# Kernel optimization log

Hardware: AMD Instinct MI355X
Metric: run time of the kernel (lower is better)

Reference implementation:

```python
import math
import jax
import jax.numpy as jnp
from jax import lax

D_MODEL = 2048
BATCH = 2
SEQ = 4096
DEPTH = 4

GRID_W = 64
CTX_LEN = 256
N_MIXERS = 3
N_MOD = 9
NORM_EPS = 1e-6
ROPE_THETA = 10000.0
NEG_INF = -1e30
D_FF = 5504
A_HEAD_DIM = 128
A_HEADS = D_MODEL // A_HEAD_DIM
A_KV_HEADS = 4
A_GROUP = A_HEADS // A_KV_HEADS
A_Q_WIDTH = A_HEADS * A_HEAD_DIM
A_KV_WIDTH = A_KV_HEADS * A_HEAD_DIM
A_WINDOW = 128
A_BLOCK = 128
B_CHUNK = 128
B_WIDTH = 3 * D_MODEL
B_GROUPS = 8
B_GROUP_W = B_WIDTH // B_GROUPS
C_HEAD_DIM = 128
C_HEADS = D_MODEL // (2 * C_HEAD_DIM)
C_WIDTH = C_HEADS * 2 * C_HEAD_DIM
C_BLOCK = 128

N_A = len(range(0, DEPTH, N_MIXERS))
N_B = len(range(1, DEPTH, N_MIXERS))
N_C = len(range(2, DEPTH, N_MIXERS))


def rms_norm(x, g, eps=NORM_EPS):
    xf = x.astype(jnp.float32)
    y = xf * lax.rsqrt(jnp.mean(xf * xf, axis=-1, keepdims=True) + eps)
    return (y * g.astype(jnp.float32)).astype(x.dtype)


def layer_norm(x, g, b, eps=NORM_EPS):
    xf = x.astype(jnp.float32)
    mu = jnp.mean(xf, axis=-1, keepdims=True)
    xc = xf - mu
    y = xc * lax.rsqrt(jnp.mean(xc * xc, axis=-1, keepdims=True) + eps)
    return (y * g.astype(jnp.float32) + b.astype(jnp.float32)).astype(x.dtype)


def axial_rope(n_tokens, head_dim):
    rows = n_tokens // GRID_W
    row = jnp.repeat(jnp.arange(rows, dtype=jnp.float32), GRID_W)
    col = jnp.tile(jnp.arange(GRID_W, dtype=jnp.float32), rows)
    axis_dim = head_dim // 2
    inv = ROPE_THETA ** (-jnp.arange(0, axis_dim, 2, dtype=jnp.float32) / axis_dim)
    ang = jnp.concatenate([row[:, None] * inv, col[:, None] * inv], axis=-1)
    return jnp.cos(ang), jnp.sin(ang)


def apply_rope(x, cos, sin):
    xr = x.reshape(*x.shape[:-1], -1, 2)
    x0, x1 = xr[..., 0], xr[..., 1]
    c = cos[:, None, :].astype(x.dtype)
    s = sin[:, None, :].astype(x.dtype)
    return jnp.stack([x0 * c - x1 * s, x0 * s + x1 * c], axis=-1).reshape(x.shape)


def swiglu(h, w_in, w_out):
    g, u = jnp.split(h @ w_in, 2, axis=-1)
    return (jax.nn.silu(g) * u) @ w_out


def _pre(t, g, m, s):
    return rms_norm(t, g[2 * s]) * (1 + m[:, :, 3 * s + 1]) + m[:, :, 3 * s]


def _post(y, g, m, s):
    return m[:, :, 3 * s + 2] * rms_norm(y, g[2 * s + 1])


def _band(t):
    b, s = t.shape[:2]
    nb = s // A_BLOCK
    tp = jnp.pad(t, ((0, 0), (A_BLOCK, A_BLOCK), (0, 0), (0, 0)))
    tp = tp.reshape(b, nb + 2, A_BLOCK, *t.shape[2:])
    return jnp.concatenate([tp[:, :-2], tp[:, 1:-1], tp[:, 2:]], axis=2)


def window_gqa(h, hc, w_in, w_out, sink, cos, sin, need_ctx):
    b, s, _ = h.shape
    L = hc.shape[1]
    nb = s // A_BLOCK
    scale = A_HEAD_DIM ** -0.5

    def proj(t):
        T = t.shape[1]
        q, k, v = jnp.split(t @ w_in, [A_Q_WIDTH, A_Q_WIDTH + A_KV_WIDTH], axis=-1)
        return (q.reshape(b, T, A_HEADS, A_HEAD_DIM),
                k.reshape(b, T, A_KV_HEADS, A_HEAD_DIM),
                v.reshape(b, T, A_KV_HEADS, A_HEAD_DIM))

    q, k, v = proj(h)
    qc, kc, vc = proj(hc)
    q = apply_rope(q, cos, sin)
    k = apply_rope(k, cos, sin)
    qb = q.reshape(b, nb, A_BLOCK, A_KV_HEADS, A_GROUP, A_HEAD_DIM)
    kb, vb = _band(k), _band(v)
    qpos = jnp.arange(nb)[:, None, None] * A_BLOCK + jnp.arange(A_BLOCK)[None, :, None]
    kpos = (jnp.arange(nb)[:, None, None] - 1) * A_BLOCK + jnp.arange(3 * A_BLOCK)[None, None, :]
    valid = (jnp.abs(kpos - qpos) <= A_WINDOW) & (kpos >= 0) & (kpos < s)
    s_band = jnp.einsum('bnqkgd,bnmkd->bnkgqm', qb, kb).astype(jnp.float32) * scale
    s_band = jnp.where(valid[None, :, None, None], s_band, NEG_INF)
    s_ctx = jnp.einsum('bnqkgd,blkd->bnkgql', qb, kc).astype(jnp.float32) * scale
    sink_l = jnp.broadcast_to(sink.reshape(A_KV_HEADS, A_GROUP, 1, 1).astype(jnp.float32), s_ctx.shape[:-1] + (1,))
    p = jax.nn.softmax(jnp.concatenate([sink_l, s_ctx, s_band], axis=-1), axis=-1).astype(v.dtype)
    o = (jnp.einsum('bnkgql,blkd->bnqkgd', p[..., 1:1 + L], vc)
         + jnp.einsum('bnkgqm,bnmkd->bnqkgd', p[..., 1 + L:], vb))
    y = o.reshape(b, s, A_Q_WIDTH) @ w_out
    yc = None
    if need_ctx:
        qg = qc.reshape(b, L, A_KV_HEADS, A_GROUP, A_HEAD_DIM)
        sc = jnp.einsum('blkgd,bmkd->bkglm', qg, kc).astype(jnp.float32) * scale
        sink_c = jnp.broadcast_to(sink.reshape(A_KV_HEADS, A_GROUP, 1, 1).astype(jnp.float32), sc.shape[:-1] + (1,))
        pc = jax.nn.softmax(jnp.concatenate([sink_c, sc], axis=-1), axis=-1)[..., 1:].astype(vc.dtype)
        oc = jnp.einsum('bkglm,bmkd->blkgd', pc, vc)
        yc = oc.reshape(b, L, A_Q_WIDTH) @ w_out
    return y, yc


def chunk_mlp(t, w_in, vn_g, vn_b, w_s, b_s, w_out):
    b, T, _ = t.shape
    u, v = jnp.split(jax.nn.gelu(t @ w_in), 2, axis=-1)
    v = layer_norm(v, vn_g, vn_b)
    v = v.reshape(b, T // B_CHUNK, B_CHUNK, B_GROUPS, B_GROUP_W)
    v = jnp.einsum('gpq,bnqgc->bnpgc', w_s, v) + b_s.T[:, :, None]
    return (u * v.reshape(b, T, B_WIDTH)) @ w_out


def diff_attn(h, hc, w_in, w_out, lq1, lk1, lq2, lk2, subln_g, lam_init, cos, sin, need_ctx):
    b, s, _ = h.shape
    L = hc.shape[1]
    nb = s // C_BLOCK
    scale = C_HEAD_DIM ** -0.5
    lam = (jnp.exp(jnp.sum(lq1.astype(jnp.float32) * lk1.astype(jnp.float32)))
           - jnp.exp(jnp.sum(lq2.astype(jnp.float32) * lk2.astype(jnp.float32))) + lam_init)

    def proj(t):
        T = t.shape[1]
        q, k, v = jnp.split(t @ w_in, 3, axis=-1)
        return (q.reshape(b, T, C_HEADS, 2, C_HEAD_DIM),
                k.reshape(b, T, C_HEADS, 2, C_HEAD_DIM),
                v.reshape(b, T, C_HEADS, 2 * C_HEAD_DIM))

    def rope2(t):
        return apply_rope(t.reshape(b, s, 2 * C_HEADS, C_HEAD_DIM), cos, sin).reshape(t.shape)

    def finish(o):
        o = rms_norm(o, subln_g) * (1 - lam_init)
        return o.reshape(o.shape[0], o.shape[1], C_WIDTH) @ w_out

    q, k, v = proj(h)
    qc, kc, vc = proj(hc)
    q, k = rope2(q), rope2(k)
    qblocks = jnp.moveaxis(q.reshape(b, nb, C_BLOCK, C_HEADS, 2, C_HEAD_DIM), 1, 0)

    def block(qb):
        s_ctx = jnp.einsum('bqhcd,bkhcd->bhcqk', qb, kc).astype(jnp.float32) * scale
        s_lat = jnp.einsum('bqhcd,bkhcd->bhcqk', qb, k).astype(jnp.float32) * scale
        p = jax.nn.softmax(jnp.concatenate([s_ctx, s_lat], axis=-1), axis=-1)
        a = (p[:, :, 0] - lam * p[:, :, 1]).astype(v.dtype)
        return (jnp.einsum('bhqk,bkhe->bqhe', a[..., :L], vc)
                + jnp.einsum('bhqk,bkhe->bqhe', a[..., L:], v))

    o = lax.map(block, qblocks)
    o = jnp.moveaxis(o, 0, 1).reshape(b, s, C_HEADS, 2 * C_HEAD_DIM)
    y = finish(o)
    yc = None
    if need_ctx:
        sc = jnp.einsum('bqhcd,bkhcd->bhcqk', qc, kc).astype(jnp.float32) * scale
        pc = jax.nn.softmax(sc, axis=-1)
        ac = (pc[:, :, 0] - lam * pc[:, :, 1]).astype(vc.dtype)
        yc = finish(jnp.einsum('bhqk,bkhe->bqhe', ac, vc))
    return y, yc


def setup_inputs(seed: int = 0) -> dict:
    key = jax.random.key(seed)
    ks = jax.random.split(key, 32)
    D = D_MODEL

    def nrm(k, shape, s):
        return jax.random.normal(k, shape, jnp.float32) * s

    return {
        'x': nrm(ks[0], (BATCH, SEQ, D), 1.0),
        'c': nrm(ks[1], (BATCH, D), 1.0),
        'ctx': nrm(ks[2], (BATCH, CTX_LEN, D), 1.0),
        'c_ctx': nrm(ks[3], (D,), 1.0),
        'ada_w': nrm(ks[4], (DEPTH, D, N_MOD * D), 0.5 * D ** -0.5),
        'ada_b': nrm(ks[5], (DEPTH, N_MOD * D), 0.01),
        'norm_g': 1.0 + nrm(ks[6], (DEPTH, 6, D), 0.02),
        'ffn_w_in': nrm(ks[7], (DEPTH, 2, D, 2 * D_FF), D ** -0.5),
        'ffn_w_out': nrm(ks[8], (DEPTH, 2, D_FF, D), D_FF ** -0.5),
        'a_w_in': nrm(ks[9], (N_A, D, A_Q_WIDTH + 2 * A_KV_WIDTH), D ** -0.5),
        'a_w_out': nrm(ks[10], (N_A, A_Q_WIDTH, D), A_Q_WIDTH ** -0.5),
        'a_sink': nrm(ks[11], (N_A, A_HEADS), 1.0),
        'b_w_in': nrm(ks[12], (N_B, D, 2 * B_WIDTH), D ** -0.5),
        'b_vnorm_g': 1.0 + nrm(ks[13], (N_B, B_WIDTH), 0.02),
        'b_vnorm_b': nrm(ks[14], (N_B, B_WIDTH), 0.02),
        'b_ws': nrm(ks[15], (N_B, B_GROUPS, B_CHUNK, B_CHUNK), B_CHUNK ** -0.5),
        'b_bs': 1.0 + nrm(ks[16], (N_B, B_GROUPS, B_CHUNK), 0.1),
        'b_w_out': nrm(ks[17], (N_B, B_WIDTH, D), B_WIDTH ** -0.5),
        'c_w_in': nrm(ks[18], (N_C, D, 3 * C_WIDTH), D ** -0.5),
        'c_w_out': nrm(ks[19], (N_C, C_WIDTH, D), C_WIDTH ** -0.5),
        'c_lq1': nrm(ks[20], (N_C, C_HEAD_DIM), 0.1),
        'c_lk1': nrm(ks[21], (N_C, C_HEAD_DIM), 0.1),
        'c_lq2': nrm(ks[22], (N_C, C_HEAD_DIM), 0.1),
        'c_lk2': nrm(ks[23], (N_C, C_HEAD_DIM), 0.1),
        'c_subln_g': 1.0 + nrm(ks[24], (N_C, 2 * C_HEAD_DIM), 0.02),
    }


def reference(x, c, ctx, c_ctx, ada_w, ada_b, norm_g, ffn_w_in, ffn_w_out,
              a_w_in, a_w_out, a_sink,
              b_w_in, b_vnorm_g, b_vnorm_b, b_ws, b_bs, b_w_out,
              c_w_in, c_w_out, c_lq1, c_lk1, c_lq2, c_lk2, c_subln_g):
    b, s, d = x.shape
    cos, sin = axial_rope(s, A_HEAD_DIM)
    for i in range(DEPTH):
        kind, j = i % N_MIXERS, i // N_MIXERS
        ctx_live = i < DEPTH - 1
        ctx_read = ctx_live or kind != 1
        g = norm_g[i]
        m = (jax.nn.silu(c) @ ada_w[i] + ada_b[i]).reshape(b, 1, N_MOD, d)
        x = x + 0.5 * _post(swiglu(_pre(x, g, m, 0), ffn_w_in[i, 0], ffn_w_out[i, 0]), g, m, 0)
        hc = None
        if ctx_read:
            mc = (jax.nn.silu(c_ctx) @ ada_w[i] + ada_b[i]).reshape(1, 1, N_MOD, d)
            ctx = ctx + 0.5 * _post(swiglu(_pre(ctx, g, mc, 0), ffn_w_in[i, 0], ffn_w_out[i, 0]), g, mc, 0)
            hc = _pre(ctx, g, mc, 1)
        h = _pre(x, g, m, 1)
        if kind == 0:
            y, yc = window_gqa(h, hc, a_w_in[j], a_w_out[j], a_sink[j], cos, sin, ctx_live)
        elif kind == 1:
            y = chunk_mlp(h, b_w_in[j], b_vnorm_g[j], b_vnorm_b[j], b_ws[j], b_bs[j], b_w_out[j])
            yc = chunk_mlp(hc, b_w_in[j], b_vnorm_g[j], b_vnorm_b[j], b_ws[j], b_bs[j], b_w_out[j]) if ctx_live else None
        else:
            lam_init = 0.8 - 0.6 * math.exp(-0.3 * i)
            y, yc = diff_attn(h, hc, c_w_in[j], c_w_out[j], c_lq1[j], c_lk1[j], c_lq2[j], c_lk2[j],
                              c_subln_g[j], lam_init, cos, sin, ctx_live)
        x = x + _post(y, g, m, 1)
# ... rest of the reference not shown
```

## Files before the change

kernel.hip:

```cpp
#include <hip/hip_runtime.h>
#include <cstdio>
#include <cstdint>
#include <cmath>

#ifndef MK_PER_PHASE
#define MK_PER_PHASE 0
#endif

namespace pg8 {
#define PG8_LAS __attribute__((address_space(3)))
typedef unsigned short bf16_t;
typedef short bf16x8 __attribute__((ext_vector_type(8)));
typedef float f32x4 __attribute__((ext_vector_type(4)));
typedef unsigned u32x4 __attribute__((ext_vector_type(4)));
__device__ __forceinline__ int opaque_tid() { int t = threadIdx.x; asm volatile("" : "+v"(t)); return t; }
constexpr int BM = 256, BK = 64, HALF = 128, HTB = HALF * BK * 2  , STAGE_BYTES = 8 * HTB, NXCD = 8, WGM = 8;

__host__ __device__ __forceinline__ int lds_byte(int r, int c) { const int st = (r >> 4) * 2 + (c >> 5), rr = r & 15, cc = c & 31, ob = rr * 64 + cc * 2; return st * 1024 + (ob ^ (((ob >> 9) & 1) << 5)); }
__host__ __device__ __forceinline__ void stage_rc(int b, int& R, int& C) { const int st = b / 1024, sb = b % 1024, swz = sb ^ (((sb >> 9) & 1) << 5); R = (st >> 1) * 16 + swz / 64; C = (st & 1) * 32 + (swz % 64) / 2; }
__host__ __device__ __forceinline__ int perm32(int rho) { const int n = rho >> 4, i = rho & 15; return 8 * (i >> 2) + 4 * n + (i & 3); }

struct Unit { int pm, pn; };
struct Gemm { const bf16_t* A; const bf16_t* Bt; int M, N, K, lda; };

struct StaticOrder {
    int nM, nN, nwg, G, c;
    __host__ __device__ void init(int M, int N, int G_, int c_) { nM = M / BM; nN = N / BM; nwg = nM * nN; G = G_; c = c_; }
// ... 363 lines not shown
#undef TROW
#undef SLOAD
#undef SWRITE
#undef SWAIT
#undef RESC
#undef WMASK
}
#undef KSWZ
#undef SBAR
}

constexpr int NWAVES = 8;
constexpr int DM = 2048, NBATCH = 2, SEQ = 4096, MLAT = NBATCH * SEQ, CTXL = 256, MCTX = NBATCH * CTXL, MALL = MLAT + MCTX;
constexpr int DFF = 5504, NFC1 = 2 * DFF, NLAYER = 4, NMODC = 9 * DM;
constexpr int A_N = 3072, B_N = 12288, B_W = 6144, C_N = 6144;
constexpr float EPS = 1e-6f;
constexpr size_t MiB = 1u << 20;
constexpr size_t WS_CTL = 0, CTL_BYTES = 2 * MiB;
constexpr size_t WS_MODT = 2 * MiB;
constexpr size_t WS_ROPE = 3 * MiB;
constexpr size_t WS_XC = 5 * MiB;
constexpr size_t WS_STATS = 9 * MiB;
constexpr size_t WS_BSW = 10 * MiB;
constexpr size_t WS_WFC1 = 11 * MiB;
constexpr size_t WS_WFC2 = WS_WFC1 + 344 * MiB;
constexpr size_t WS_WAIN = WS_WFC2 + 172 * MiB;
constexpr size_t WS_WAOUT = WS_WAIN + 24 * MiB;
constexpr size_t WS_WBIN = WS_WAOUT + 16 * MiB;
constexpr size_t WS_WBOUT = WS_WBIN + 48 * MiB;
constexpr size_t WS_WCIN = WS_WBOUT + 24 * MiB;
constexpr size_t WS_WCOUT = WS_WCIN + 24 * MiB;
constexpr size_t WS_H = WS_WCOUT + 8 * MiB;
constexpr size_t WS_HID = WS_H + 34 * MiB;
constexpr size_t WS_Y = WS_HID + 92 * MiB;
constexpr size_t WS_QKV = WS_Y + 68 * MiB;
constexpr size_t WS_AO = WS_QKV + 204 * MiB;
constexpr size_t WS_OC = WS_AO + 34 * MiB;
constexpr size_t WS_END = WS_OC + 136 * MiB;
static_assert((size_t)8 * NFC1 * DM * 2 <= 344 * MiB && (size_t)8 * DM * DFF * 2 <= 172 * MiB && (size_t)MALL * DFF * 2 <= 92 * MiB && (size_t)MALL * B_N * 2 <= 204 * MiB, "ws map");
constexpr int CW_BAR = 4096;
constexpr int RING_BYTES = 131072, MISC_OFF = RING_BYTES + 320, LDS_BYTES = 147456;

#define GAS __attribute__((address_space(1)))
#define LAS __attribute__((address_space(3)))
typedef unsigned short bf16;
typedef unsigned v4u __attribute__((ext_vector_type(4)));
// ... 64 lines not shown
        if (old + 1u == (gen + 1u) * nloc) {
            __builtin_amdgcn_fence(__ATOMIC_RELEASE, "agent");
            asm volatile("s_waitcnt vmcnt(0)" ::: "memory");
            const unsigned og = xb_add(&bar[XB_TOP], 1u);
            const unsigned tg = og / nx;
            if (og + 1u == (tg + 1u) * nx) xb_add(&bar[XB_TOPGEN], 1u);
            else XB_SPIN(xb_ld(&bar[XB_TOPGEN]) == tg, bar);
            __builtin_amdgcn_fence(__ATOMIC_ACQUIRE, "agent");
            xb_add(&bar[XB_XGEN(b.x)], 1u);
            asm volatile("s_waitcnt vmcnt(0)" ::: "memory");
        } else {
            XB_SPIN(xb_ld(&bar[XB_XGEN(b.x)]) == gen, bar);
            __builtin_amdgcn_fence(__ATOMIC_ACQUIRE, "agent");
            asm volatile("s_waitcnt vmcnt(0)" ::: "memory");
        }
    }
    __syncthreads();
}

__device__ __forceinline__ void transpose_item(const float* W, int K, int N, bf16* WT, int fc1map, LAS float* scr, int item, int lane) {
    const int nblk = N / 32, kb = item / nblk, nb = item % nblk, k0 = 64 * kb, n0 = 32 * nb;
    int rowbase = n0;
    if (fc1map) { rowbase = (n0 < DFF) ? 256 * (n0 / 128) + (n0 % 128) : 256 * ((n0 - DFF) / 128) + 128 + ((n0 - DFF) % 128); }
#pragma unroll 8
    for (int i = 0; i < 32; ++i) { const int kk = 2 * i + (lane >> 5); scr[kk * 33 + (lane & 31)] = W[(size_t)(k0 + kk) * N + n0 + (lane & 31)]; }
    LDS_WAIT(); asm volatile("" ::: "memory");
    const int c = lane & 7;
#pragma unroll
    for (int j = 0; j < 4; ++j) { const int n = (lane >> 3) + 8 * j; const LAS float* s = scr + (8 * c) * 33 + n;
        v4u o; o.x = pk2(s[0 * 33], s[1 * 33]); o.y = pk2(s[2 * 33], s[3 * 33]); o.z = pk2(s[4 * 33], s[5 * 33]); o.w = pk2(s[6 * 33], s[7 * 33]);
        *(GAS v4u*)(WT + (size_t)(rowbase + n) * K + k0 + 8 * c) = o; }
    LDS_WAIT(); asm volatile("" ::: "memory");
}

struct KArgs { const float* in[25]; float* out; unsigned char* ws; int ph_lo, ph_hi, li; float lam_init; };

__device__ __forceinline__ float* modt(unsigned char* ws, int layer, int slot, int modrow, int which) { return (float*)(ws + WS_MODT) + ((size_t)(((layer * 3 + slot) * 3 + modrow) * 3 + which)) * DM; }

__device__ __forceinline__ void prologue_phase(const KArgs& args, LAS unsigned char* L, int bx, int G) {
    const int tid = pg8::opaque_tid(), lane = tid & 63, wave = __builtin_amdgcn_readfirstlane(tid >> 6);
    unsigned char* ws = args.ws;
    LAS float* sl = (LAS float*)L;
    for (int i = tid; i < 3 * DM; i += NWAVES * 64) { const int r = i / DM, k = i % DM; const float v = (r < 2) ? args.in[1][r * DM + k] : args.in[3][k]; sl[i] = v / (1.0f + expf(-v)); }
    __syncthreads();
    LAS float* part = (LAS float*)(L + 24576);
    for (int item = bx; item < NLAYER * 72; item += G) {
        const int layer = item / 72, n0 = (item % 72) * 256;
        const float* W = args.in[4] + ((size_t)layer * DM + wave * 256) * NMODC + n0 + lane * 4;
// ... 13 lines not shown
        __syncthreads();
    }
    {
        LAS float* scr = (LAS float*)(L + 49152 + wave * 8448);
        const int gw = bx * NWAVES + wave, NGW = G * NWAVES;
        constexpr int I_FC1 = (DM / 64) * (NFC1 / 32), I_FC2 = (DFF / 64) * (DM / 32), I_AIN = (DM / 64) * (A_N / 32), I_SQ = (DM / 64) * (DM / 32), I_BIN = (DM / 64) * (B_N / 32), I_BOUT = (B_W / 64) * (DM / 32), I_CIN = (DM / 64) * (C_N / 32);
        constexpr int NITEMS = 8 * I_FC1 + 8 * I_FC2 + 2 * I_AIN + 2 * I_SQ + I_BIN + I_BOUT + I_CIN + I_SQ;
        for (int it = gw; it < NITEMS; it += NGW) {
            int r = it;
            if (r < 8 * I_FC1) { const int mat = r / I_FC1; transpose_item(args.in[7] + (size_t)mat * DM * NFC1, DM, NFC1, (bf16*)(ws + WS_WFC1) + (size_t)mat * NFC1 * DM, 1, scr, r % I_FC1, lane); continue; } r -= 8 * I_FC1;
            if (r < 8 * I_FC2) { const int mat = r / I_FC2; transpose_item(args.in[8] + (size_t)mat * DFF * DM, DFF, DM, (bf16*)(ws + WS_WFC2) + (size_t)mat * DM * DFF, 0, scr, r % I_FC2, lane); continue; } r -= 8 * I_FC2;
            if (r < 2 * I_AIN) { const int mat = r / I_AIN; transpose_item(args.in[9] + (size_t)mat * DM * A_N, DM, A_N, (bf16*)(ws + WS_WAIN) + (size_t)mat * A_N * DM, 0, scr, r % I_AIN, lane); continue; } r -= 2 * I_AIN;
            if (r < 2 * I_SQ) { const int mat = r / I_SQ; transpose_item(args.in[10] + (size_t)mat * DM * DM, DM, DM, (bf16*)(ws + WS_WAOUT) + (size_t)mat * DM * DM, 0, scr, r % I_SQ, lane); continue; } r -= 2 * I_SQ;
            if (r < I_BIN) { transpose_item(args.in[12], DM, B_N, (bf16*)(ws + WS_WBIN), 0, scr, r, lane); continue; } r -= I_BIN;
            if (r < I_BOUT) { transpose_item(args.in[17], B_W, DM, (bf16*)(ws + WS_WBOUT), 0, scr, r, lane); continue; } r -= I_BOUT;
            if (r < I_CIN) { transpose_item(args.in[18], DM, C_N, (bf16*)(ws + WS_WCIN), 0, scr, r, lane); continue; } r -= I_CIN;
            transpose_item(args.in[19], DM, DM, (bf16*)(ws + WS_WCOUT), 0, scr, r, lane);
        }
    }
    for (int e = bx * NWAVES * 64 + tid; e < SEQ * 64; e += G * NWAVES * 64) { const int t = e >> 6, p = e & 63, pi = p & 31;
        const float inv = (float)pow(10000.0, -(double)pi / 32.0); const float ang = (float)((p < 32) ? (t >> 6) : (t & 63)) * inv;
        float* o = (float*)(ws + WS_ROPE) + (size_t)e * 2; o[0] = (float)cos((double)ang); o[1] = (float)sin((double)ang); }
    for (int e = bx * NWAVES * 64 + tid; e < 8 * 128 * 128; e += G * NWAVES * 64) ((bf16*)(ws + WS_BSW))[e] = (bf16)f2bf(args.in[15][e]);
}

__device__ __forceinline__ void norm_phase(const float* xs_lat, const float* xs_ctx, float* xd_lat, float* xd_ctx, const float* Y, const float* postT, const float* preT, bf16* H, int nrows) {
    const int tid = pg8::opaque_tid(), lane = tid & 63, gw = blockIdx.x * NWAVES + __builtin_amdgcn_readfirstlane(tid >> 6), NGW = gridDim.x * NWAVES;
    for (int row = gw; row < nrows; row += NGW) {
        const int modrow = row < SEQ ? 0 : (row < MLAT ? 1 : 2);
        const float* xs = (row < MLAT) ? xs_lat + (size_t)row * DM : xs_ctx + (size_t)(row - MLAT) * DM;
        float* xd = (row < MLAT) ? xd_lat + (size_t)row * DM : xd_ctx + (size_t)(row - MLAT) * DM;
        f32x4 xv[8];
#pragma unroll
        for (int j = 0; j < 8; ++j) xv[j] = *(const f32x4*)(xs + 256 * j + 4 * lane);
        if (Y) {
            const float* yr = Y + (size_t)row * DM; const float* At = postT + (size_t)modrow * 3 * DM;
            f32x4 yv[8]; float ss = 0.f;
#pragma unroll
            for (int j = 0; j < 8; ++j) { yv[j] = *(const f32x4*)(yr + 256 * j + 4 * lane); ss += (yv[j].x * yv[j].x + yv[j].y * yv[j].y) + (yv[j].z * yv[j].z + yv[j].w * yv[j].w); }
            const float ry = 1.0f / sqrtf(wave_sum(ss) * (1.0f / DM) + EPS);
#pragma unroll
            for (int j = 0; j < 8; ++j) { const f32x4 a = *(const f32x4*)(At + 256 * j + 4 * lane); xv[j] += yv[j] * ry * a; }
        }
#pragma unroll
        for (int j = 0; j < 8; ++j) *(f32x4*)(xd + 256 * j + 4 * lane) = xv[j];
        if (H) {
            const float* Bt = preT + (size_t)(modrow * 3 + 1) * DM; const float* Ct = preT + (size_t)(modrow * 3 + 2) * DM;
            float ss = 0.f;
#pragma unroll
            for (int j = 0; j < 8; ++j) ss += (xv[j].x * xv[j].x + xv[j].y * xv[j].y) + (xv[j].z * xv[j].z + xv[j].w * xv[j].w);
            const float rx = 1.0f / sqrtf(wave_sum(ss) * (1.0f / DM) + EPS);
            bf16* hr = H + (size_t)row * DM;
#pragma unroll
            for (int j = 0; j < 8; ++j) { const f32x4 b = *(const f32x4*)(Bt + 256 * j + 4 * lane), c = *(const f32x4*)(Ct + 256 * j + 4 * lane); const f32x4 h = xv[j] * rx * b + c;
                v2u o; o.x = pk2(h.x, h.y); o.y = pk2(h.z, h.w); *(v2u*)(hr + 256 * j + 4 * lane) = o; }
        }
    }
}
__device__ __forceinline__ void vstats_phase(const bf16* QKV, float* stats, int nrows) {
    const int tid = pg8::opaque_tid(), lane = tid & 63, gw = blockIdx.x * NWAVES + __builtin_amdgcn_readfirstlane(tid >> 6), NGW = gridDim.x * NWAVES;
    for (int row = gw; row < nrows; row += NGW) {
        const bf16* vr = QKV + (size_t)row * B_N + B_W + lane * 8; bf16x8 raw[12]; float s = 0.f;
// ... 35 lines not shown
        const int col = cbase + 32 * wave + r32;
#pragma unroll
        for (int mb = 0; mb < 4; ++mb)
#pragma unroll
            for (int r = 0; r < 16; ++r) { const int p = mb * 32 + (r & 3) + 8 * (r >> 2) + 4 * hi; bf16* up = QKV + (size_t)(row0 + p) * B_N + col;
                *up = (bf16)f2bf(bf2f(*up) * (acc[mb][r] + bs[g * 128 + p])); }
        __syncthreads();
    }
}
__device__ __forceinline__ void combine_phase(const float* OC, bf16* AO, const float* lq1, const float* lk1, const float* lq2, const float* lk2, const float* sg, float lam_init, int nrows) {
    const int tid = pg8::opaque_tid(), lane = tid & 63, gw = blockIdx.x * NWAVES + __builtin_amdgcn_readfirstlane(tid >> 6), NGW = gridDim.x * NWAVES;
    const float d1 = wave_sum(lq1[lane] * lk1[lane] + lq1[lane + 64] * lk1[lane + 64]), d2 = wave_sum(lq2[lane] * lk2[lane] + lq2[lane + 64] * lk2[lane + 64]);
    const float lam = expf(d1) - expf(d2) + lam_init;
    const f32x4 gv = *(const f32x4*)(sg + 4 * lane) * (1.0f - lam_init);
    for (int row = gw; row < nrows; row += NGW) {
        const float* orow = OC + (size_t)row * 4096; bf16* ar = AO + (size_t)row * DM;
#pragma unroll
        for (int h = 0; h < 8; ++h) { const f32x4 a = *(const f32x4*)(orow + (2 * h) * 256 + 4 * lane), b = *(const f32x4*)(orow + (2 * h + 1) * 256 + 4 * lane); const f32x4 o = a - lam * b;
            const float rs = 1.0f / sqrtf(wave_sum((o.x * o.x + o.y * o.y) + (o.z * o.z + o.w * o.w)) * (1.0f / 256.0f) + EPS); const f32x4 v = o * rs * gv;
            v2u w; w.x = pk2(v.x, v.y); w.y = pk2(v.z, v.w); *(v2u*)(ar + h * 256 + 4 * lane) = w; }
    }
}

__global__ void __launch_bounds__(NWAVES * 64, 2) fwd(KArgs args) {
    extern __shared__ __attribute__((aligned(16))) unsigned char lds[];
    LAS unsigned char* L = (LAS unsigned char*)lds;
    const int tid = threadIdx.x, G = gridDim.x, bx = blockIdx.x;
    unsigned char* ws = args.ws;
    for (int u = tid; u < (LDS_BYTES - RING_BYTES) / 4; u += NWAVES * 64) ((LAS unsigned*)(L + RING_BYTES))[u] = 0u;
    __syncthreads();
    const int lo = args.ph_lo, hi = args.ph_hi;
    XcdBarrier bar; bar.bar = (unsigned*)(ws + WS_CTL) + CW_BAR + args.li * XCD_BAR_WORDS; bar.x = 0; bar.st = (volatile LAS unsigned*)(L + MISC_OFF + 32);
    if (hi - lo > 1) bar = xcd_barrier_post((unsigned*)(ws + WS_CTL) + CW_BAR + args.li * XCD_BAR_WORDS, (volatile LAS unsigned*)(L + MISC_OFF + 32));
    int ph = 0;
#define PHASE_BEGIN if (ph >= lo && ph < hi) {
#define PHASE_END   if (ph + 1 < hi) xcd_barrier(bar); } ++ph;
    float* XL = args.out; float* XC = (float*)(ws + WS_XC);
    bf16* H = (bf16*)(ws + WS_H); bf16* HID = (bf16*)(ws + WS_HID); float* Y = (float*)(ws + WS_Y); bf16* QKV = (bf16*)(ws + WS_QKV); bf16* AO = (bf16*)(ws + WS_AO); float* OC = (float*)(ws + WS_OC);
    const float* ROPE = (const float*)(ws + WS_ROPE);

    PHASE_BEGIN
#ifndef OFF_PRO
    prologue_phase(args, L, bx, G);
#endif
    PHASE_END
    PHASE_BEGIN norm_phase(args.in[0], args.in[2], XL, XC, nullptr, nullptr, modt(ws, 0, 0, 0, 0), H, MALL); PHASE_END

    for (int sl = 0; sl < 3 * NLAYER; ++sl) {
        const int layer = sl / 3, typ = sl % 3, kind = layer % 3, jm = layer / 3; const bool lastl = (layer == NLAYER - 1);
        const int Mrows = (lastl && typ >= 1) ? MLAT : MALL;
        pg8::Gemm gy;
        if (typ != 1) {
            const int f = (typ == 0) ? 0 : 1;
            PHASE_BEGIN
                pg8::Gemm g{H, (const bf16*)(ws + WS_WFC1) + (size_t)(layer * 2 + f) * NFC1 * DM, Mrows, NFC1, DM, DM}; pg8::StaticOrder S; S.init(Mrows, NFC1, G, bx);
                pg8::EpiSwiglu E{HID, DFF};
                #ifndef OFF_FC1
                pg8::gemm_phase<pg8::EpiSwiglu, pg8::StaticOrder, true, true, DM, DM>(L, g, S, E);
#endif
            PHASE_END
            gy = pg8::Gemm{HID, (const bf16*)(ws + WS_WFC2) + (size_t)(layer * 2 + f) * DM * DFF, Mrows, DM, DFF, DFF};
        } else {
            if (kind != 1) {
                PHASE_BEGIN
                    const int N = (kind == 0) ? A_N : C_N;
                    pg8::Gemm g{H, (kind == 0) ? (const bf16*)(ws + WS_WAIN) + (size_t)jm * A_N * DM : (const bf16*)(ws + WS_WCIN), MALL, N, DM, DM}; pg8::StaticOrder S; S.init(MALL, N, G, bx);
                    pg8::EpiBf16X<0> E{QKV, N, ROPE, (kind == 0) ? 2560 : 4096};
                    #ifndef OFF_ROPE
                    pg8::gemm_phase<pg8::EpiBf16X<0>, pg8::StaticOrder, true, true, DM, DM>(L, g, S, E);
#endif
                PHASE_END
            } else {
                PHASE_BEGIN
                    pg8::Gemm g{H, (const bf16*)(ws + WS_WBIN), MALL, B_N, DM, DM}; pg8::StaticOrder S; S.init(MALL, B_N, G, bx);
                    pg8::EpiBf16X<1> E{QKV, B_N, nullptr, 0};
                    #ifndef OFF_GELU
                    pg8::gemm_phase<pg8::EpiBf16X<1>, pg8::StaticOrder, true, true, DM, DM>(L, g, S, E);
#endif
                PHASE_END
            }
            if (kind == 0) {
                PHASE_BEGIN
                    const int nlat = NBATCH * 16 * 16, nall = nlat + (lastl ? 0 : NBATCH * 16);
                    for (int u = bx; u < nall; u += G) {
                        att::Args a; a.qkv = QKV; a.ld = A_N; a.n0 = 4; a.has_sink = 1; a.out = AO; a.ldo = DM;
                        if (u < nlat) { const int qb = u & 15, h = (u >> 4) & 15, b = u >> 8;
                            a.qrow0 = b * SEQ + qb * 256; a.qcol = h * 128; a.kcol = 2048 + (h >> 2) * 128; a.vcol = 2560 + (h >> 2) * 128; a.ctxrow0 = MLAT + b * CTXL; a.latrow0 = b * SEQ;
                            a.kstart = qb * 256 - 128; a.n1 = 8; a.qpos0 = qb * 256; a.sink = args.in[11][jm * 16 + h]; a.ocol = h * 128; }
                        else { const int cu = u - nlat, h = cu & 15, b = cu >> 4;
                            a.qrow0 = MLAT + b * CTXL; a.qcol = h * 128; a.kcol = 2048 + (h >> 2) * 128; a.vcol = 2560 + (h >> 2) * 128; a.ctxrow0 = MLAT + b * CTXL; a.latrow0 = b * SEQ;
                            a.kstart = 0; a.n1 = 0; a.qpos0 = 0; a.sink = args.in[11][jm * 16 + h]; a.ocol = h * 128; }
                        #ifndef OFF_ATTA
                        att::attn_unit<true, true, A_N>(a, (char*)lds);
#endif
                    }
                PHASE_END
                gy = pg8::Gemm{AO, (const bf16*)(ws + WS_WAOUT) + (size_t)jm * DM * DM, Mrows, DM, DM, DM};
            } else if (kind == 1) {
                PHASE_BEGIN vstats_phase(QKV, (float*)(ws + WS_STATS), MALL); PHASE_END
                PHASE_BEGIN
#ifndef OFF_SPA
                spatial_phase(QKV, (const bf16*)(ws + WS_BSW), (const float*)(ws + WS_STATS), args.in[13], args.in[14], args.in[16], L, MALL / 128, bx, G);
#endif
                PHASE_END
                gy = pg8::Gemm{QKV, (const bf16*)(ws + WS_WBOUT), Mrows, DM, B_W, B_N};
            } else {
                PHASE_BEGIN
                    const int nlat = NBATCH * 32 * 16, nall = nlat + (lastl ? 0 : NBATCH * 32);
                    for (int u = bx; u < nall; u += G) {
                        att::Args a; a.qkv = QKV; a.ld = C_N; a.n0 = 4; a.has_sink = 0; a.sink = 0.f; a.out = OC; a.ldo = 4096; a.kstart = 0; a.qpos0 = 0;
                        int b, combo;
                        if (u < nlat) { const int qb = u & 15; combo = (u >> 4) & 31; b = u >> 9; a.qrow0 = b * SEQ + qb * 256; a.n1 = 64; }
                        else { const int cu = u - nlat; combo = cu & 31; b = cu >> 5; a.qrow0 = MLAT + b * CTXL; a.n1 = 0; }
                        const int hc = combo >> 1, vh = combo & 1;
                        a.qcol = hc * 128; a.kcol = 2048 + hc * 128; a.vcol = 4096 + (hc >> 1) * 256 + vh * 128; a.ctxrow0 = MLAT + b * CTXL; a.latrow0 = b * SEQ; a.ocol = hc * 256 + vh * 128;
                        #ifndef OFF_ATTC
                        att::attn_unit<false, false, C_N>(a, (char*)lds);
#endif
                    }
                PHASE_END
                PHASE_BEGIN combine_phase(OC, AO, args.in[20], args.in[21], args.in[22], args.in[23], args.in[24], args.lam_init, MALL); PHASE_END
                gy = pg8::Gemm{AO, (const bf16*)(ws + WS_WCOUT), Mrows, DM, DM, DM};
            }
        }
        PHASE_BEGIN
            pg8::StaticOrder S; S.init(gy.M, DM, G, bx); pg8::EpiF32 E{Y, DM};
            #ifndef OFF_GY
            if (typ != 1) pg8::gemm_phase<pg8::EpiF32, pg8::StaticOrder, true, true, DFF, DFF>(L, gy, S, E);
            else if (kind == 1) pg8::gemm_phase<pg8::EpiF32, pg8::StaticOrder, true, true, B_W, B_N>(L, gy, S, E);
            else pg8::gemm_phase<pg8::EpiF32, pg8::StaticOrder, true, true, DM, DM>(L, gy, S, E);
#endif
        PHASE_END
        PHASE_BEGIN
            const bool fin = (sl == 3 * NLAYER - 1);
            const int nl = (typ == 2) ? layer + 1 : layer, ns = (typ == 2) ? 0 : typ + 1;
            norm_phase(XL, XC, XL, XC, Y, modt(ws, layer, typ, 0, 0), fin ? nullptr : modt(ws, nl, ns, 0, 0), fin ? nullptr : H, Mrows);
        PHASE_END
    }
#undef PHASE_BEGIN
#undef PHASE_END
}

static int count_phases() { int n = 2; for (int sl = 0; sl < 3 * NLAYER; ++sl) { const int layer = sl / 3, typ = sl % 3, kind = layer % 3; n += (typ != 1) ? 3 : (kind == 0 ? 4 : 5); } return n; }
extern "C" void kernel_launch(void* const* d_in, const int* in_sizes, int n_in, void* d_out, int out_size, void* d_ws, size_t ws_size, hipStream_t stream) {
    static int grid = 0;
    if (grid == 0) {
        if (n_in != 25 || in_sizes[0] != MLAT * DM || out_size != MLAT * DM || ws_size < WS_END) { fprintf(stderr, "kernel_launch: unexpected shapes (n_in %d, in0 %d, out %d, ws %zu < %zu)\n", n_in, n_in > 0 ? in_sizes[0] : -1, out_size, ws_size, (size_t)WS_END); grid = -1; return; }
        int dev = 0, cus = 0, per_cu = 0;
        if (hipGetDevice(&dev) != hipSuccess || hipDeviceGetAttribute(&cus, hipDeviceAttributeMultiprocessorCount, dev) != hipSuccess) { grid = -1; return; }
        if (hipFuncSetAttribute((const void*)fwd, hipFuncAttributeMaxDynamicSharedMemorySize, LDS_BYTES) != hipSuccess) { fprintf(stderr, "kernel_launch: hipFuncSetAttribute failed\n"); grid = -1; return; }
        if (hipOccupancyMaxActiveBlocksPerMultiprocessor(&per_cu, (const void*)fwd, NWAVES * 64, LDS_BYTES) != hipSuccess || per_cu < 1) fprintf(stderr, "kernel_launch: occupancy query reports %d\n", per_cu);
        (void)hipGetLastError();
        grid = cus;
    }
    if (grid < 0) return;
    if (hipMemsetAsync((char*)d_ws + WS_CTL, 0, CTL_BYTES, stream) != hipSuccess) return;
    KArgs a{};
    for (int i = 0; i < 25; ++i) a.in[i] = (const float*)d_in[i];
// ... 11 lines not shown
```

Measured before the change: 7.857 ms.

## Store GEMM outputs as bf16, split ctx rows into split-K tiles, stage small params

The output projection now writes bf16 instead of fp32 into Y, and norm_phase unpacks bf16. Context rows (512) are removed from the main GEMM and computed by a new ctx_tile routine that splits K across 8 waves and reduces through LDS. Small per-layer parameters are copied into a workspace block, the weight transpose loads all 32 values into registers before the LDS store, and PROBE_ID timing-repeat hooks are added (off by default). Rounding Y to bf16 before the residual add lowers precision, and the split-K ctx path adds extra reductions and barriers.

```diff
diff --git a/kernel.hip b/kernel.hip
--- a/kernel.hip
+++ b/kernel.hip
@@ -3,6 +3,9 @@
 #include <cstdint>
 #include <cmath>
 
+#ifndef PROBE_ID
+#define PROBE_ID 0
+#endif
 #ifndef MK_PER_PHASE
 #define MK_PER_PHASE 0
 #endif
@@ -412,6 +415,8 @@
 constexpr size_t WS_XC = 5 * MiB;
 constexpr size_t WS_STATS = 9 * MiB;
 constexpr size_t WS_BSW = 10 * MiB;
+constexpr size_t WS_SMALL = 10 * MiB + 512 * 1024;
+constexpr int SM_SINK = 0, SM_VNG = 64, SM_VNB = SM_VNG + 6144, SM_BS = SM_VNB + 6144, SM_LQ1 = SM_BS + 1024, SM_LK1 = SM_LQ1 + 128, SM_LQ2 = SM_LK1 + 128, SM_LK2 = SM_LQ2 + 128, SM_SUBG = SM_LK2 + 128, SM_END = SM_SUBG + 256;
 constexpr size_t WS_WFC1 = 11 * MiB;
 constexpr size_t WS_WFC2 = WS_WFC1 + 344 * MiB;
 constexpr size_t WS_WAIN = WS_WFC2 + 172 * MiB;
@@ -522,8 +527,11 @@
     const int nblk = N / 32, kb = item / nblk, nb = item % nblk, k0 = 64 * kb, n0 = 32 * nb;
     int rowbase = n0;
     if (fc1map) { rowbase = (n0 < DFF) ? 256 * (n0 / 128) + (n0 % 128) : 256 * ((n0 - DFF) / 128) + 128 + ((n0 - DFF) % 128); }
-#pragma unroll 8
-    for (int i = 0; i < 32; ++i) { const int kk = 2 * i + (lane >> 5); scr[kk * 33 + (lane & 31)] = W[(size_t)(k0 + kk) * N + n0 + (lane & 31)]; }
+    float tv[32];
+#pragma unroll
+    for (int i = 0; i < 32; ++i) tv[i] = W[(size_t)(k0 + 2 * i + (lane >> 5)) * N + n0 + (lane & 31)];
+#pragma unroll
+    for (int i = 0; i < 32; ++i) scr[(2 * i + (lane >> 5)) * 33 + (lane & 31)] = tv[i];
     LDS_WAIT(); asm volatile("" ::: "memory");
     const int c = lane & 7;
 #pragma unroll
@@ -583,9 +591,21 @@
         const float inv = (float)pow(10000.0, -(double)pi / 32.0); const float ang = (float)((p < 32) ? (t >> 6) : (t & 63)) * inv;
         float* o = (float*)(ws + WS_ROPE) + (size_t)e * 2; o[0] = (float)cos((double)ang); o[1] = (float)sin((double)ang); }
     for (int e = bx * NWAVES * 64 + tid; e < 8 * 128 * 128; e += G * NWAVES * 64) ((bf16*)(ws + WS_BSW))[e] = (bf16)f2bf(args.in[15][e]);
-}
-
-__device__ __forceinline__ void norm_phase(const float* xs_lat, const float* xs_ctx, float* xd_lat, float* xd_ctx, const float* Y, const float* postT, const float* preT, bf16* H, int nrows) {
+    if (bx == 0) { float* sm = (float*)(ws + WS_SMALL);
+        for (int e = tid; e < SM_END; e += NWAVES * 64) { float v = 0.f;
+            if (e < SM_VNG) { if (e < 32) v = args.in[11][e]; }
+            else if (e < SM_VNB) v = args.in[13][e - SM_VNG];
+            else if (e < SM_BS) v = args.in[14][e - SM_VNB];
+            else if (e < SM_LQ1) v = args.in[16][e - SM_BS];
+            else if (e < SM_LK1) v = args.in[20][e - SM_LQ1];
+            else if (e < SM_LQ2) v = args.in[21][e - SM_LK1];
+            else if (e < SM_LK2) v = args.in[22][e - SM_LQ2];
+            else if (e < SM_SUBG) v = args.in[23][e - SM_LK2];
+            else v = args.in[24][e - SM_SUBG];
+            sm[e] = v; } }
+}
+
+__device__ __forceinline__ void norm_phase(const float* xs_lat, const float* xs_ctx, float* xd_lat, float* xd_ctx, const bf16* Y, const float* postT, const float* preT, bf16* H, int nrows) {
     const int tid = pg8::opaque_tid(), lane = tid & 63, gw = blockIdx.x * NWAVES + __builtin_amdgcn_readfirstlane(tid >> 6), NGW = gridDim.x * NWAVES;
     for (int row = gw; row < nrows; row += NGW) {
         const int modrow = row < SEQ ? 0 : (row < MLAT ? 1 : 2);
@@ -595,10 +615,12 @@
 #pragma unroll
         for (int j = 0; j < 8; ++j) xv[j] = *(const f32x4*)(xs + 256 * j + 4 * lane);
         if (Y) {
-            const float* yr = Y + (size_t)row * DM; const float* At = postT + (size_t)modrow * 3 * DM;
+            const bf16* yr = Y + (size_t)row * DM; const float* At = postT + (size_t)modrow * 3 * DM;
             f32x4 yv[8]; float ss = 0.f;
 #pragma unroll
-            for (int j = 0; j < 8; ++j) { yv[j] = *(const f32x4*)(yr + 256 * j + 4 * lane); ss += (yv[j].x * yv[j].x + yv[j].y * yv[j].y) + (yv[j].z * yv[j].z + yv[j].w * yv[j].w); }
+            for (int j = 0; j < 8; ++j) { const v2u raw = *(const v2u*)(yr + 256 * j + 4 * lane);
+                yv[j].x = __builtin_bit_cast(float, raw.x << 16); yv[j].y = __builtin_bit_cast(float, raw.x & 0xffff0000u); yv[j].z = __builtin_bit_cast(float, raw.y << 16); yv[j].w = __builtin_bit_cast(float, raw.y & 0xffff0000u);
+                ss += (yv[j].x * yv[j].x + yv[j].y * yv[j].y) + (yv[j].z * yv[j].z + yv[j].w * yv[j].w); }
             const float ry = 1.0f / sqrtf(wave_sum(ss) * (1.0f / DM) + EPS);
 #pragma unroll
             for (int j = 0; j < 8; ++j) { const f32x4 a = *(const f32x4*)(At + 256 * j + 4 * lane); xv[j] += yv[j] * ry * a; }
@@ -680,31 +702,79 @@
     }
 }
 
+template <int K, int LDA>
+__device__ __forceinline__ void ctx_tile(const bf16* A, const bf16* Bt, bf16* Yc, int tile, LAS unsigned char* L) {
+    const int tid = pg8::opaque_tid(), lane = tid & 63, wave = __builtin_amdgcn_readfirstlane(tid >> 6), r32 = lane & 31, hi = lane >> 5;
+    const int row0 = (tile >> 5) * 64, col0 = (tile & 31) * 64;
+    constexpr int NB = K / 64;
+    static_assert(K % 64 == 0, "K must be a multiple of 64");
+    LAS unsigned char* W = L + wave * 16384;
+    const int lr = lane >> 3, lc = lane & 7;
+    const bf16* ag = A + (size_t)(row0 + lr) * LDA + lc * 8;
+    const bf16* bg = Bt + (size_t)(col0 + lr) * K + lc * 8;
+    const int wofs = lr * 128 + ((lc ^ (lr & 7)) << 4);
+    const int rofs = r32 * 128;
+    f32x16 acc00 = {}, acc01 = {}, acc10 = {}, acc11 = {};
+    bf16x8 ga[8], gb[8];
+    int kb = wave;
+    if (kb < NB) {
+#pragma unroll
+        for (int i = 0; i < 8; ++i) { ga[i] = *(const bf16x8*)(ag + (size_t)(8 * i) * LDA + kb * 64); gb[i] = *(const bf16x8*)(bg + (size_t)(8 * i) * K + kb * 64); }
+    }
+    for (; kb < NB; kb += 8) {
+#pragma unroll
+        for (int i = 0; i < 8; ++i) { *(LAS bf16x8*)(W + i * 1024 + wofs) = ga[i]; *(LAS bf16x8*)(W + 8192 + i * 1024 + wofs) = gb[i]; }
+        if (kb + 8 < NB) {
+#pragma unroll
+            for (int i = 0; i < 8; ++i) { ga[i] = *(const bf16x8*)(ag + (size_t)(8 * i) * LDA + (kb + 8) * 64); gb[i] = *(const bf16x8*)(bg + (size_t)(8 * i) * K + (kb + 8) * 64); }
+        }
+#pragma unroll
+        for (int s = 0; s < 4; ++s) { const int ch = (((2 * s + hi) ^ (r32 & 7)) << 4);
+            const bf16x8 a0 = *(const LAS bf16x8*)(W + rofs + ch), a1 = *(const LAS bf16x8*)(W + 4096 + rofs + ch), b0 = *(const LAS bf16x8*)(W + 8192 + rofs + ch), b1 = *(const LAS bf16x8*)(W + 12288 + rofs + ch);
+            acc00 = __builtin_amdgcn_mfma_f32_32x32x16_bf16(a0, b0, acc00, 0, 0, 0); acc01 = __builtin_amdgcn_mfma_f32_32x32x16_bf16(a0, b1, acc01, 0, 0, 0);
+            acc10 = __builtin_amdgcn_mfma_f32_32x32x16_bf16(a1, b0, acc10, 0, 0, 0); acc11 = __builtin_amdgcn_mfma_f32_32x32x16_bf16(a1, b1, acc11, 0, 0, 0); }
+    }
+    LDS_WAIT(); asm volatile("" ::: "memory");
+    LAS float* red = (LAS float*)L + wave * 4096;
+#pragma unroll
+    for (int r = 0; r < 16; ++r) { const int m = (r & 3) + 8 * (r >> 2) + 4 * hi;
+        red[m * 64 + r32] = acc00[r]; red[m * 64 + 32 + r32] = acc01[r]; red[(32 + m) * 64 + r32] = acc10[r]; red[(32 + m) * 64 + 32 + r32] = acc11[r]; }
+    __syncthreads();
+    { const int o = tid * 8, m = o >> 6, n = o & 63; f32x4 s0 = {0.f, 0.f, 0.f, 0.f}, s1 = s0;
+#pragma unroll
+      for (int w = 0; w < 8; ++w) { s0 += *(const LAS f32x4*)((LAS float*)L + w * 4096 + o); s1 += *(const LAS f32x4*)((LAS float*)L + w * 4096 + o + 4); }
+      v4u w4; w4.x = pk2(s0.x, s0.y); w4.y = pk2(s0.z, s0.w); w4.z = pk2(s1.x, s1.y); w4.w = pk2(s1.z, s1.w);
+      *(v4u*)(Yc + (size_t)(row0 + m) * DM + col0 + n) = w4; }
+    __syncthreads();
+}
+
 __global__ void __launch_bounds__(NWAVES * 64, 2) fwd(KArgs args) {
     extern __shared__ __attribute__((aligned(16))) unsigned char lds[];
     LAS unsigned char* L = (LAS unsigned char*)lds;
     const int tid = threadIdx.x, G = gridDim.x, bx = blockIdx.x;
-    unsigned char* ws = args.ws;
+    unsigned char* ws0 = args.ws;
     for (int u = tid; u < (LDS_BYTES - RING_BYTES) / 4; u += NWAVES * 64) ((LAS unsigned*)(L + RING_BYTES))[u] = 0u;
     __syncthreads();
     const int lo = args.ph_lo, hi = args.ph_hi;
-    XcdBarrier bar; bar.bar = (unsigned*)(ws + WS_CTL) + CW_BAR + args.li * XCD_BAR_WORDS; bar.x = 0; bar.st = (volatile LAS unsigned*)(L + MISC_OFF + 32);
-    if (hi - lo > 1) bar = xcd_barrier_post((unsigned*)(ws + WS_CTL) + CW_BAR + args.li * XCD_BAR_WORDS, (volatile LAS unsigned*)(L + MISC_OFF + 32));
+    XcdBarrier bar; bar.bar = (unsigned*)(ws0 + WS_CTL) + CW_BAR + args.li * XCD_BAR_WORDS; bar.x = 0; bar.st = (volatile LAS unsigned*)(L + MISC_OFF + 32);
+    if (hi - lo > 1) bar = xcd_barrier_post((unsigned*)(ws0 + WS_CTL) + CW_BAR + args.li * XCD_BAR_WORDS, (volatile LAS unsigned*)(L + MISC_OFF + 32));
     int ph = 0;
 #define PHASE_BEGIN if (ph >= lo && ph < hi) {
 #define PHASE_END   if (ph + 1 < hi) xcd_barrier(bar); } ++ph;
-    float* XL = args.out; float* XC = (float*)(ws + WS_XC);
-    bf16* H = (bf16*)(ws + WS_H); bf16* HID = (bf16*)(ws + WS_HID); float* Y = (float*)(ws + WS_Y); bf16* QKV = (bf16*)(ws + WS_QKV); bf16* AO = (bf16*)(ws + WS_AO); float* OC = (float*)(ws + WS_OC);
-    const float* ROPE = (const float*)(ws + WS_ROPE);
-
+#define SETUP_PTRS() unsigned char* ws = args.ws; asm volatile("" : "+s"(ws)); float* XL = args.out; asm volatile("" : "+s"(XL)); float* XC = (float*)(ws + WS_XC); \
+    bf16* H = (bf16*)(ws + WS_H); bf16* HID = (bf16*)(ws + WS_HID); bf16* Y = (bf16*)(ws + WS_Y); bf16* QKV = (bf16*)(ws + WS_QKV); bf16* AO = (bf16*)(ws + WS_AO); float* OC = (float*)(ws + WS_OC); \
+    const float* ROPE = (const float*)(ws + WS_ROPE); const float* SM = (const float*)(ws + WS_SMALL); (void)XC; (void)HID; (void)Y; (void)QKV; (void)AO; (void)OC; (void)ROPE; (void)SM; (void)H
+
+    { SETUP_PTRS();
     PHASE_BEGIN
 #ifndef OFF_PRO
-    prologue_phase(args, L, bx, G);
+    for (int rep_ = 0; rep_ < (PROBE_ID == 1 ? 2 : 1); ++rep_) { prologue_phase(args, L, bx, G); }
 #endif
     PHASE_END
-    PHASE_BEGIN norm_phase(args.in[0], args.in[2], XL, XC, nullptr, nullptr, modt(ws, 0, 0, 0, 0), H, MALL); PHASE_END
+    PHASE_BEGIN norm_phase(args.in[0], args.in[2], XL, XC, nullptr, nullptr, modt(ws, 0, 0, 0, 0), H, MALL); PHASE_END }
 
     for (int sl = 0; sl < 3 * NLAYER; ++sl) {
+        SETUP_PTRS();
         const int layer = sl / 3, typ = sl % 3, kind = layer % 3, jm = layer / 3; const bool lastl = (layer == NLAYER - 1);
         const int Mrows = (lastl && typ >= 1) ? MLAT : MALL;
         pg8::Gemm gy;
@@ -714,7 +784,7 @@
                 pg8::Gemm g{H, (const bf16*)(ws + WS_WFC1) + (size_t)(layer * 2 + f) * NFC1 * DM, Mrows, NFC1, DM, DM}; pg8::StaticOrder S; S.init(Mrows, NFC1, G, bx);
                 pg8::EpiSwiglu E{HID, DFF};
                 #ifndef OFF_FC1
-                pg8::gemm_phase<pg8::EpiSwiglu, pg8::StaticOrder, true, true, DM, DM>(L, g, S, E);
+                for (int rep_ = 0; rep_ < (PROBE_ID == 2 ? 2 : 1); ++rep_) { pg8::gemm_phase<pg8::EpiSwiglu, pg8::StaticOrder, true, true, DM, DM>(L, g, S, E); }
 #endif
             PHASE_END
             gy = pg8::Gemm{HID, (const bf16*)(ws + WS_WFC2) + (size_t)(layer * 2 + f) * DM * DFF, Mrows, DM, DFF, DFF};
@@ -725,7 +795,7 @@
                     pg8::Gemm g{H, (kind == 0) ? (const bf16*)(ws + WS_WAIN) + (size_t)jm * A_N * DM : (const bf16*)(ws + WS_WCIN), MALL, N, DM, DM}; pg8::StaticOrder S; S.init(MALL, N, G, bx);
                     pg8::EpiBf16X<0> E{QKV, N, ROPE, (kind == 0) ? 2560 : 4096};
                     #ifndef OFF_ROPE
-                    pg8::gemm_phase<pg8::EpiBf16X<0>, pg8::StaticOrder, true, true, DM, DM>(L, g, S, E);
+                    for (int rep_ = 0; rep_ < (PROBE_ID == 8 ? 2 : 1); ++rep_) { pg8::gemm_phase<pg8::EpiBf16X<0>, pg8::StaticOrder, true, true, DM, DM>(L, g, S, E); }
 #endif
                 PHASE_END
             } else {
@@ -733,7 +803,7 @@
                     pg8::Gemm g{H, (const bf16*)(ws + WS_WBIN), MALL, B_N, DM, DM}; pg8::StaticOrder S; S.init(MALL, B_N, G, bx);
                     pg8::EpiBf16X<1> E{QKV, B_N, nullptr, 0};
                     #ifndef OFF_GELU
-                    pg8::gemm_phase<pg8::EpiBf16X<1>, pg8::StaticOrder, true, true, DM, DM>(L, g, S, E);
+                    for (int rep_ = 0; rep_ < (PROBE_ID == 9 ? 2 : 1); ++rep_) { pg8::gemm_phase<pg8::EpiBf16X<1>, pg8::StaticOrder, true, true, DM, DM>(L, g, S, E); }
 #endif
                 PHASE_END
             }
@@ -744,12 +814,12 @@
                         att::Args a; a.qkv = QKV; a.ld = A_N; a.n0 = 4; a.has_sink = 1; a.out = AO; a.ldo = DM;
                         if (u < nlat) { const int qb = u & 15, h = (u >> 4) & 15, b = u >> 8;
                             a.qrow0 = b * SEQ + qb * 256; a.qcol = h * 128; a.kcol = 2048 + (h >> 2) * 128; a.vcol = 2560 + (h >> 2) * 128; a.ctxrow0 = MLAT + b * CTXL; a.latrow0 = b * SEQ;
-                            a.kstart = qb * 256 - 128; a.n1 = 8; a.qpos0 = qb * 256; a.sink = args.in[11][jm * 16 + h]; a.ocol = h * 128; }
+                            a.kstart = qb * 256 - 128; a.n1 = 8; a.qpos0 = qb * 256; a.sink = SM[SM_SINK + jm * 16 + h]; a.ocol = h * 128; }
                         else { const int cu = u - nlat, h = cu & 15, b = cu >> 4;
                             a.qrow0 = MLAT + b * CTXL; a.qcol = h * 128; a.kcol = 2048 + (h >> 2) * 128; a.vcol = 2560 + (h >> 2) * 128; a.ctxrow0 = MLAT + b * CTXL; a.latrow0 = b * SEQ;
-                            a.kstart = 0; a.n1 = 0; a.qpos0 = 0; a.sink = args.in[11][jm * 16 + h]; a.ocol = h * 128; }
+                            a.kstart = 0; a.n1 = 0; a.qpos0 = 0; a.sink = SM[SM_SINK + jm * 16 + h]; a.ocol = h * 128; }
                         #ifndef OFF_ATTA
-                        att::attn_unit<true, true, A_N>(a, (char*)lds);
+                        for (int rep_ = 0; rep_ < (PROBE_ID == 7 ? 2 : 1); ++rep_) { att::attn_unit<true, true, A_N>(a, (char*)lds); }
 #endif
                     }
                 PHASE_END
@@ -758,7 +828,7 @@
                 PHASE_BEGIN vstats_phase(QKV, (float*)(ws + WS_STATS), MALL); PHASE_END
                 PHASE_BEGIN
 #ifndef OFF_SPA
-                spatial_phase(QKV, (const bf16*)(ws + WS_BSW), (const float*)(ws + WS_STATS), args.in[13], args.in[14], args.in[16], L, MALL / 128, bx, G);
+                spatial_phase(QKV, (const bf16*)(ws + WS_BSW), (const float*)(ws + WS_STATS), SM + SM_VNG, SM + SM_VNB, SM + SM_BS, L, MALL / 128, bx, G);
 #endif
                 PHASE_END
                 gy = pg8::Gemm{QKV, (const bf16*)(ws + WS_WBOUT), Mrows, DM, B_W, B_N};
@@ -773,25 +843,29 @@
                         const int hc = combo >> 1, vh = combo & 1;
                         a.qcol = hc * 128; a.kcol = 2048 + hc * 128; a.vcol = 4096 + (hc >> 1) * 256 + vh * 128; a.ctxrow0 = MLAT + b * CTXL; a.latrow0 = b * SEQ; a.ocol = hc * 256 + vh * 128;
                         #ifndef OFF_ATTC
-                        att::attn_unit<false, false, C_N>(a, (char*)lds);
+                        for (int rep_ = 0; rep_ < (PROBE_ID == 6 ? 2 : 1); ++rep_) { att::attn_unit<false, false, C_N>(a, (char*)lds); }
 #endif
                     }
                 PHASE_END
-                PHASE_BEGIN combine_phase(OC, AO, args.in[20], args.in[21], args.in[22], args.in[23], args.in[24], args.lam_init, MALL); PHASE_END
+                PHASE_BEGIN combine_phase(OC, AO, SM + SM_LQ1, SM + SM_LK1, SM + SM_LQ2, SM + SM_LK2, SM + SM_SUBG, args.lam_init, MALL); PHASE_END
                 gy = pg8::Gemm{AO, (const bf16*)(ws + WS_WCOUT), Mrows, DM, DM, DM};
             }
         }
         PHASE_BEGIN
-            pg8::StaticOrder S; S.init(gy.M, DM, G, bx); pg8::EpiF32 E{Y, DM};
-            #ifndef OFF_GY
-            if (typ != 1) pg8::gemm_phase<pg8::EpiF32, pg8::StaticOrder, true, true, DFF, DFF>(L, gy, S, E);
-            else if (kind == 1) pg8::gemm_phase<pg8::EpiF32, pg8::StaticOrder, true, true, B_W, B_N>(L, gy, S, E);
-            else pg8::gemm_phase<pg8::EpiF32, pg8::StaticOrder, true, true, DM, DM>(L, gy, S, E);
-#endif
+            const bool hasctx = (gy.M == MALL); gy.M = MLAT;
+            pg8::StaticOrder S; S.init(MLAT, DM, G, bx); pg8::EpiBf16X<2> E{Y, DM, nullptr, 0};
+            bf16* Yc = Y + (size_t)MLAT * DM;
+            if (typ != 1) { for (int rep_ = 0; rep_ < (PROBE_ID == 3 ? 2 : 1); ++rep_) { pg8::gemm_phase<pg8::EpiBf16X<2>, pg8::StaticOrder, true, true, DFF, DFF>(L, gy, S, E); }
+                for (int rep_ = 0; rep_ < (PROBE_ID == 4 ? 2 : 1); ++rep_) { if (hasctx) for (int t = bx; t < 256; t += G) ctx_tile<DFF, DFF>(gy.A + (size_t)MLAT * DFF, gy.Bt, Yc, t, L); } }
+            else if (kind == 1) { pg8::gemm_phase<pg8::EpiBf16X<2>, pg8::StaticOrder, true, true, B_W, B_N>(L, gy, S, E);
+                if (hasctx) for (int t = bx; t < 256; t += G) ctx_tile<B_W, B_N>(gy.A + (size_t)MLAT * B_N, gy.Bt, Yc, t, L); }
+            else { pg8::gemm_phase<pg8::EpiBf16X<2>, pg8::StaticOrder, true, true, DM, DM>(L, gy, S, E);
+                if (hasctx) for (int t = bx; t < 256; t += G) ctx_tile<DM, DM>(gy.A + (size_t)MLAT * DM, gy.Bt, Yc, t, L); }
         PHASE_END
         PHASE_BEGIN
             const bool fin = (sl == 3 * NLAYER - 1);
             const int nl = (typ == 2) ? layer + 1 : layer, ns = (typ == 2) ? 0 : typ + 1;
+            if (PROBE_ID == 5) norm_phase(XL, XC, (float*)(ws + WS_END), (float*)(ws + WS_END + 64 * MiB), Y, modt(ws, layer, typ, 0, 0), fin ? nullptr : modt(ws, nl, ns, 0, 0), fin ? nullptr : (bf16*)(ws + WS_END + 72 * MiB), Mrows);
             norm_phase(XL, XC, XL, XC, Y, modt(ws, layer, typ, 0, 0), fin ? nullptr : modt(ws, nl, ns, 0, 0), fin ? nullptr : H, Mrows);
         PHASE_END
     }
```

Result: faster. 7.425 ms (-5.5%).
